# Performance work log

Hardware: AMD Instinct MI355X
Metric: run time of the kernel (lower is better)

Reference implementation:

```python
"""Hybrid diffusion-backbone trunk over latent tokens with an un-noised context prefix.

Inputs:
  x      (BATCH, SEQ, D_MODEL)      noisy latent tokens (flattened GRID_W-wide grid)
  c      (BATCH, D_MODEL)           per-sample conditioning vector (timestep + pooled cond)
  ctx    (BATCH, CTX_LEN, D_MODEL)  context tokens (prefix, no grid)
  c_ctx  (D_MODEL,)                 learned conditioning vector used for context tokens
  per-layer weights stacked on a leading DEPTH axis, final norm gain.
Output:
  (BATCH, SEQ, D_MODEL) latent stream after DEPTH layers and a final RMSNorm.

Each layer: adaLN-modulated RMSNorm -> single combined input projection feeding four
parallel token mixers (bidirectional RG-LRU, 2-D Fourier, multi-scale pooling, short
gated conv) -> per-branch projection to D_MODEL -> per-channel sigmoid-gated sum ->
output projection -> gated residual; then adaLN-modulated RMSNorm -> squared-ReLU MLP
-> gated residual. Context tokens use the same weights, read only context; the RG-LRU
latent scans start from the final context scan state of the same direction.
"""
import jax, jax.numpy as jnp
from jax import lax

D_MODEL = 1024
BATCH = 32
SEQ = 2048
DEPTH = 2

CTX_LEN = 256
GRID_W = 64

D_LRU = 512
LRU_BLOCKS = 8
LRU_BLOCK = D_LRU // LRU_BLOCKS
LRU_CONV = 4
LRU_CONV_LEFT = 2
LRU_C = 8.0
D_FOURIER = 256
D_POOL = 256
POOL_WINDOWS = (2, 4, 8, 16)
POOL_GROUP = D_POOL // len(POOL_WINDOWS)
D_SCONV = 256
SCONV_WIDTH = 3
SCONV_LEFT = 1
N_BRANCH = 4
D_FF = 4 * D_MODEL
N_MOD = 6
EPS = 1e-6

OFF_LRU_X = 0
OFF_LRU_G = OFF_LRU_X + D_LRU
OFF_FOURIER = OFF_LRU_G + D_LRU
OFF_POOL = OFF_FOURIER + D_FOURIER
OFF_SCONV = OFF_POOL + D_POOL
OFF_GATE = OFF_SCONV + 3 * D_SCONV
N_IN = OFF_GATE + N_BRANCH * D_MODEL


def rmsnorm(x, g):
    xf = x.astype(jnp.float32)
    y = xf * lax.rsqrt(jnp.mean(xf * xf, axis=-1, keepdims=True) + EPS)
    return (y * g.astype(jnp.float32)).astype(x.dtype)


def modulate(u, shift, scale):
    return u * (1.0 + scale) + shift


def depthwise_conv(x, w, left):
    k, ch = w.shape
    return lax.conv_general_dilated(
        x, w[:, None, :].astype(x.dtype), window_strides=(1,),
        padding=[(left, k - 1 - left)],
        dimension_numbers=("NWC", "WIO", "NWC"), feature_group_count=ch)


def rglru_bidir(xa, w_a, b_a, w_x, b_x, lam, h0):
    """Two RG-LRU scans (dir 0 forward, dir 1 backward) with separate parameters.
    xa (B, L, D_LRU); w_a, w_x (2, H, bs, bs); b_a, b_x, lam (2, D_LRU); h0 (2, B, D_LRU).
    Returns h (2, B, L, D_LRU) in each direction's scan order (dir 1 is reversed)."""
    bn, length, _ = xa.shape
    xf = xa.astype(jnp.float32)
    xs = jnp.stack([xf, xf[:, ::-1]], axis=0)
    xh = xs.reshape(2, bn, length, LRU_BLOCKS, LRU_BLOCK)
    r = jax.nn.sigmoid(jnp.einsum('dblhi,dhij->dblhj', xh, w_a.astype(jnp.float32))
                       .reshape(2, bn, length, D_LRU) + b_a.astype(jnp.float32)[:, None, None])
    gi = jax.nn.sigmoid(jnp.einsum('dblhi,dhij->dblhj', xh, w_x.astype(jnp.float32))
                        .reshape(2, bn, length, D_LRU) + b_x.astype(jnp.float32)[:, None, None])
    log_a = -LRU_C * r * jax.nn.softplus(-lam.astype(jnp.float32))[:, None, None]
    a = jnp.exp(log_a)
    b = jnp.sqrt(-jnp.expm1(2.0 * log_a)) * (gi * xs)
    b = b.at[:, :, 0].add(a[:, :, 0] * h0)

    def combine(e1, e2):
        a1, b1 = e1
        a2, b2 = e2
        return a1 * a2, a2 * b1 + b2

    _, h = lax.associative_scan(combine, (a, b), axis=2)
    return h


def fourier_mix(u):
    return jnp.fft.fft2(u.astype(jnp.float32), axes=(1, 2), norm="ortho").real.astype(u.dtype)


def multiscale_pool(u, pool_w, pool_scale):
    length = u.shape[2]
    uf = u.astype(jnp.float32)
    cs = jnp.pad(jnp.cumsum(uf, axis=2), ((0, 0), (0, 0), (1, 0), (0, 0)))
    t = jnp.arange(length)
    outs = []
    for gidx, w in enumerate(POOL_WINDOWS):
        lo = jnp.maximum(t - w // 2, 0)
        hi = jnp.minimum(t + w // 2, length)
        sl = slice(gidx * POOL_GROUP, (gidx + 1) * POOL_GROUP)
        csg = cs[..., sl]
        mean = (jnp.take(csg, hi, axis=2) - jnp.take(csg, lo, axis=2)) / (hi - lo).astype(jnp.float32)[:, None]
        outs.append(mean - uf[..., sl])
    p = jnp.concatenate(outs, axis=-1)
    shp = p.shape
    p = jnp.einsum('bnlgi,gij->bnlgj', p.reshape(shp[:-1] + (len(POOL_WINDOWS), POOL_GROUP)),
                   pool_w.astype(jnp.float32)).reshape(shp)
    return (p * pool_scale.astype(jnp.float32)).astype(u.dtype)


def token_mixer(u, pool_rows, h0, w_in, conv_w, conv_b, w_a, b_a, w_x, b_x, lam,
                pool_w, pool_scale, sconv_w, w_br_lru, w_br_fourier, w_br_pool,
                w_br_sconv, w_out):
    """u (B, L, D_MODEL) normalised+modulated tokens of ONE sequence (context or latent).
    Returns mixer output (B, L, D_MODEL) and final RG-LRU states (2, B, D_LRU)."""
    bn, length, _ = u.shape
    z = u @ w_in
    xa = depthwise_conv(z[..., OFF_LRU_X:OFF_LRU_G], conv_w, LRU_CONV_LEFT) + conv_b
    h = rglru_bidir(xa, w_a, b_a, w_x, b_x, lam, h0)
    h_last = h[:, :, -1]
    y_lru = ((h[0] + h[1][:, ::-1]) * jax.nn.gelu(z[..., OFF_LRU_G:OFF_FOURIER].astype(jnp.float32))).astype(u.dtype)
    y_fourier = fourier_mix(z[..., OFF_FOURIER:OFF_POOL])
    zp = z[..., OFF_POOL:OFF_SCONV].reshape(bn, pool_rows, length // pool_rows, D_POOL)
    y_pool = multiscale_pool(zp, pool_w, pool_scale).reshape(bn, length, D_POOL)
    zs = z[..., OFF_SCONV:OFF_GATE]
    gb, gc, hs = zs[..., :D_SCONV], zs[..., D_SCONV:2 * D_SCONV], zs[..., 2 * D_SCONV:]
    y_sconv = gb * depthwise_conv(gc * hs, sconv_w, SCONV_LEFT)
    gates = jax.nn.sigmoid(z[..., OFF_GATE:].reshape(bn, length, N_BRANCH, D_MODEL))
    merged = (gates[:, :, 0] * (y_lru @ w_br_lru)
              + gates[:, :, 1] * (y_fourier @ w_br_fourier)
              + gates[:, :, 2] * (y_pool @ w_br_pool)
              + gates[:, :, 3] * (y_sconv @ w_br_sconv))
    return merged @ w_out, h_last


def sqrelu_mlp(u, w1, w2):
    return jnp.square(jax.nn.relu(u @ w1)) @ w2


def setup_inputs(seed: int = 0) -> dict:
    key = jax.random.key(seed)
    ks = jax.random.split(key, 32)

    def nrm(k, shape, scale):
        return jax.random.normal(k, shape, jnp.float32) * scale

    u_lam = jax.random.uniform(ks[14], (DEPTH, 2, D_LRU), jnp.float32, 0.9, 0.999)
    a_lam = u_lam ** (1.0 / LRU_C)
    return {
        "x": nrm(ks[0], (BATCH, SEQ, D_MODEL), 1.0),
        "c": nrm(ks[1], (BATCH, D_MODEL), 1.0),
        "ctx": nrm(ks[2], (BATCH, CTX_LEN, D_MODEL), 1.0),
        "c_ctx": nrm(ks[3], (D_MODEL,), 1.0),
        "w_mod": nrm(ks[4], (DEPTH, D_MODEL, N_MOD * D_MODEL), 0.5 * D_MODEL ** -0.5),
        "b_mod": nrm(ks[5], (DEPTH, N_MOD * D_MODEL), 0.02),
        "g_norm1": 1.0 + nrm(ks[6], (DEPTH, D_MODEL), 0.02),
        "g_norm2": 1.0 + nrm(ks[7], (DEPTH, D_MODEL), 0.02),
        "w_in": nrm(ks[8], (DEPTH, D_MODEL, N_IN), D_MODEL ** -0.5),
        "lru_conv_w": nrm(ks[9], (DEPTH, LRU_CONV, D_LRU), LRU_CONV ** -0.5),
        "lru_conv_b": nrm(ks[10], (DEPTH, D_LRU), 0.02),
        "lru_w_a": nrm(ks[11], (DEPTH, 2, LRU_BLOCKS, LRU_BLOCK, LRU_BLOCK), LRU_BLOCK ** -0.5),
        "lru_b_a": nrm(ks[12], (DEPTH, 2, D_LRU), 0.1),
        "lru_w_x": nrm(ks[13], (DEPTH, 2, LRU_BLOCKS, LRU_BLOCK, LRU_BLOCK), LRU_BLOCK ** -0.5),
        "lru_b_x": nrm(ks[15], (DEPTH, 2, D_LRU), 0.1),
        "lru_lam": jnp.log(a_lam) - jnp.log1p(-a_lam),
        "pool_w": nrm(ks[16], (DEPTH, len(POOL_WINDOWS), POOL_GROUP, POOL_GROUP), POOL_GROUP ** -0.5),
        "pool_scale": 1.0 + nrm(ks[17], (DEPTH, D_POOL), 0.1),
        "sconv_w": nrm(ks[18], (DEPTH, SCONV_WIDTH, D_SCONV), SCONV_WIDTH ** -0.5),
        "w_br_lru": nrm(ks[19], (DEPTH, D_LRU, D_MODEL), D_LRU ** -0.5),
        "w_br_fourier": nrm(ks[20], (DEPTH, D_FOURIER, D_MODEL), D_FOURIER ** -0.5),
        "w_br_pool": nrm(ks[21], (DEPTH, D_POOL, D_MODEL), D_POOL ** -0.5),
        "w_br_sconv": nrm(ks[22], (DEPTH, D_SCONV, D_MODEL), D_SCONV ** -0.5),
        "w_out": nrm(ks[23], (DEPTH, D_MODEL, D_MODEL), D_MODEL ** -0.5),
        "w_ff1": nrm(ks[24], (DEPTH, D_MODEL, D_FF), D_MODEL ** -0.5),
        "w_ff2": nrm(ks[25], (DEPTH, D_FF, D_MODEL), D_FF ** -0.5),
        "g_final": 1.0 + nrm(ks[26], (D_MODEL,), 0.02),
    }


def reference(x, c, ctx, c_ctx, w_mod, b_mod, g_norm1, g_norm2, w_in, lru_conv_w, lru_conv_b,
              lru_w_a, lru_b_a, lru_w_x, lru_b_x, lru_lam, pool_w, pool_scale, sconv_w,
              w_br_lru, w_br_fourier, w_br_pool, w_br_sconv, w_out, w_ff1, w_ff2, g_final):
    bn = x.shape[0]
    rows = x.shape[1] // GRID_W
    for l in range(DEPTH):
        mixer_params = (w_in[l], lru_conv_w[l], lru_conv_b[l], lru_w_a[l], lru_b_a[l],
                        lru_w_x[l], lru_b_x[l], lru_lam[l], pool_w[l], pool_scale[l], sconv_w[l],
                        w_br_lru[l], w_br_fourier[l], w_br_pool[l], w_br_sconv[l], w_out[l])
        mod = (jax.nn.silu(c) @ w_mod[l] + b_mod[l]).reshape(bn, N_MOD, 1, D_MODEL)
        mod_c = (jax.nn.silu(c_ctx) @ w_mod[l] + b_mod[l]).reshape(N_MOD, D_MODEL)
        uc = modulate(rmsnorm(ctx, g_norm1[l]), mod_c[0], mod_c[1])
        h_zero = jnp.zeros((2, bn, D_LRU), jnp.float32)
        if l < DEPTH - 1:
            yc, h_ctx = token_mixer(uc, 1, h_zero, *mixer_params)
            ctx = ctx + mod_c[2] * yc
            ctx = ctx + mod_c[5] * sqrelu_mlp(
                modulate(rmsnorm(ctx, g_norm2[l]), mod_c[3], mod_c[4]), w_ff1[l], w_ff2[l])
        else:
            xa_c = depthwise_conv(uc @ w_in[l][:, OFF_LRU_X:OFF_LRU_G], lru_conv_w[l], LRU_CONV_LEFT) + lru_conv_b[l]
            h_ctx = rglru_bidir(xa_c, lru_w_a[l], lru_b_a[l], lru_w_x[l], lru_b_x[l], lru_lam[l], h_zero)[:, :, -1]
        ux = modulate(rmsnorm(x, g_norm1[l]), mod[:, 0], mod[:, 1])
        yx, _ = token_mixer(ux, rows, h_ctx, *mixer_params)
        x = x + mod[:, 2] * yx
        x = x + mod[:, 5] * sqrelu_mlp(
            modulate(rmsnorm(x, g_norm2[l]), mod[:, 3], mod[:, 4]), w_ff1[l], w_ff2[l])
    return rmsnorm(x, g_final)
```

## Files before the change

### kernel.hip

```cpp
#include <hip/hip_runtime.h>
#include <hip/hip_cooperative_groups.h>
#include <cstdio>
#include <cstdint>
namespace cg = cooperative_groups;

#ifndef MK_COOP
#define MK_COOP 1
#endif

#define LAS __attribute__((address_space(3)))
typedef unsigned short bf16_t;
typedef short bf16x8 __attribute__((ext_vector_type(8)));
typedef float f32x4 __attribute__((ext_vector_type(4)));
typedef float f32x2 __attribute__((ext_vector_type(2)));
typedef unsigned u32x4 __attribute__((ext_vector_type(4)));
typedef unsigned u32x2 __attribute__((ext_vector_type(2)));

constexpr int NBATCH = 32, SEQ = 2048, CTXL = 256, DM = 1024, DEPTH = 2, DLRU = 512, NIN = 6400, DFF = 4096;
constexpr int NB = 16, NCH = 2;
constexpr int RL = NB * SEQ, RC = NB * CTXL, RT = RL + RC;
constexpr int ZN = 6144, YN = 1280;
constexpr int Z_LG = 512, Z_POOL = 1024, Z_SC = 1280, Z_GATE = 2048;
constexpr int Y_F = 512, Y_POOL = 768, Y_SC = 1024;
constexpr int NSC = 36;
constexpr size_t MiB = 1u << 20;
constexpr size_t WS_CTL = 0, CTL_ZERO_BYTES = 65536;
constexpr size_t WS_MOD = 1 * MiB, WS_WG = 3 * MiB, WS_SUMA = 4 * MiB, WS_SUMH = 7 * MiB, WS_DFTC = 10 * MiB, WS_DFT = 12 * MiB;
constexpr size_t WS_WIN = 28 * MiB, WS_WF = 52 * MiB, WS_WBR = 54 * MiB, WS_WOUT = 60 * MiB, WS_W1 = 64 * MiB, WS_W2 = 80 * MiB;
constexpr size_t WS_CTXW = 96 * MiB, WS_U = 128 * MiB, WS_MRG = 200 * MiB, WS_PT = 272 * MiB, WS_PTC = 304 * MiB, WS_Y = 336 * MiB, WS_Z = 432 * MiB;
constexpr size_t WS_END = WS_Z + (size_t)RT * ZN * 2;
static_assert(WS_END <= 1024 * MiB, "workspace map");
static_assert(WS_Y + (size_t)RT * YN * 2 <= WS_Z && WS_PTC + (size_t)NB * 256 * 4096 * 2 <= WS_Y && WS_MRG + (size_t)RT * DM * 2 <= WS_PT, "workspace map 2");
constexpr int LDS_BYTES = 147456, RING_BYTES = 131072, QSLOT_OFF = LDS_BYTES - 64;
constexpr int NPHASE = 2 + DEPTH * NCH * 9;

__device__ __forceinline__ float bf_lo(unsigned w) { return __uint_as_float(w << 16); }
__device__ __forceinline__ float bf_hi(unsigned w) { return __uint_as_float(w & 0xffff0000u); }
__device__ __forceinline__ unsigned cvt_pk_bf16(float lo, float hi) { unsigned r; asm volatile("v_cvt_pk_bf16_f32 %0, %1, %2" : "=v"(r) : "v"(lo), "v"(hi)); return r; }
__device__ __forceinline__ float sigm(float x) { return __builtin_amdgcn_rcpf(1.0f + __expf(-x)); }
__device__ __forceinline__ float wave_sum(float v) {
#pragma unroll
    for (int o = 1; o < 64; o <<= 1) v += __shfl_xor(v, o);
    return v;
}
#define LDS_WAIT() asm volatile("s_waitcnt lgkmcnt(0)" ::: "memory")

namespace pg8 {
constexpr int BM = 256, BK = 64, HALF = 128, HTB = HALF * BK * 2, STAGE_BYTES = 8 * HTB, NXCD = 8, WGM = 8;
__host__ __device__ __forceinline__ int lds_byte(int r, int c) { const int st = (r >> 4) * 2 + (c >> 5), rr = r & 15, cc = c & 31, ob = rr * 64 + cc * 2; return st * 1024 + (ob ^ (((ob >> 9) & 1) << 5)); }
__host__ __device__ __forceinline__ void stage_rc(int b, int& R, int& C) { const int st = b / 1024, sb = b % 1024, swz = sb ^ (((sb >> 9) & 1) << 5); R = (st >> 1) * 16 + swz / 64; C = (st & 1) * 32 + (swz % 64) / 2; }
__host__ __device__ __forceinline__ int perm32(int rho) { const int n = rho >> 4, i = rho & 15; return 8 * (i >> 2) + 4 * n + (i & 3); }

struct Unit { const char* a; const char* b; char* dst; const char* x0; const char* x1; int nt, seg, ldc; float scale; };
struct Gemm { int lda, ldb; };

__device__ __forceinline__ bool tile_of(long L, int nM, int nN, int& pm, int& pn) {
    const int nwg = nM * nN; if (L >= nwg) return false;
    int wgid = (int)L; { const int q = nwg / NXCD, r = nwg % NXCD, xcd = wgid % NXCD, off = wgid / NXCD; wgid = (xcd < r ? xcd * (q + 1) : r * (q + 1) + (xcd - r) * q) + off; }
    const int nig = WGM * nN, gid = wgid / nig, fm = gid * WGM, gsz = (nM - fm) < WGM ? (nM - fm) : WGM;
    pm = fm + ((wgid % nig) % gsz); pn = (wgid % nig) / gsz; return true;
}

struct EpiBf {
    static constexpr bool PERM = true;
    int act;
    __device__ __forceinline__ bool operator()(f32x4 (&acc)[2][2][4][2], const Unit& u, int wr, int wc, int fr, int fq) const {
        bf16_t* base = (bf16_t*)u.dst + (size_t)(wr * 64 + fr) * u.ldc + wc * 32 + 8 * fq;
        const float sc = u.scale;
#pragma unroll
        for (int ai = 0; ai < 2; ++ai)
#pragma unroll
            for (int m = 0; m < 4; ++m) { bf16_t* rowp = base + (size_t)(ai * HALF + m * 16) * u.ldc;
#pragma unroll
                for (int bj = 0; bj < 2; ++bj) { f32x4 v0 = acc[ai][bj][m][0], v1 = acc[ai][bj][m][1];
                    if (act == 1) {
#pragma unroll
                        for (int e = 0; e < 4; ++e) { const float a = fmaxf(v0[e], 0.f), b = fmaxf(v1[e], 0.f); v0[e] = a * a; v1[e] = b * b; } }
                    v0 = v0 * sc; v1 = v1 * sc;
                    u32x4 w; w.x = cvt_pk_bf16(v0[0], v0[1]); w.y = cvt_pk_bf16(v0[2], v0[3]); w.z = cvt_pk_bf16(v1[0], v1[1]); w.w = cvt_pk_bf16(v1[2], v1[3]);
                    *(u32x4*)(rowp + bj * HALF) = w; } }
        return true;
    }
};
struct EpiRes {
    static constexpr bool PERM = false;
    __device__ __forceinline__ bool operator()(f32x4 (&acc)[2][2][4][2], const Unit& u, int wr, int wc, int fr, int fq) const {
        const float* gv = (const float*)u.x1 + wc * 32 + 4 * fq;
        f32x4 g[2][2];
#pragma unroll
        for (int bj = 0; bj < 2; ++bj)
#pragma unroll
            for (int n = 0; n < 2; ++n) g[bj][n] = *(const f32x4*)(gv + bj * HALF + n * 16);
        const size_t o0 = (size_t)(wr * 64 + fr) * DM + wc * 32 + 4 * fq;
        const float* bs = (const float*)u.x0 + o0; float* od = (float*)u.dst + o0;
#pragma unroll
        for (int ai = 0; ai < 2; ++ai)
#pragma unroll
            for (int m = 0; m < 4; ++m) { const size_t off = (size_t)(ai * HALF + m * 16) * DM;
#pragma unroll
                for (int bj = 0; bj < 2; ++bj)
#pragma unroll
                    for (int n = 0; n < 2; ++n) { const f32x4 b = *(const f32x4*)(bs + off + bj * HALF + n * 16); *(f32x4*)(od + off + bj * HALF + n * 16) = b + g[bj][n] * acc[ai][bj][m][n]; }
                if (m & 1) asm volatile("" ::: "memory"); }
        return true;
    }
};
struct EpiMerge {
    static constexpr bool PERM = true;
    __device__ __forceinline__ bool operator()(f32x4 (&acc)[2][2][4][2], const Unit& u, int wr, int wc, int fr, int fq) const {
        const bf16_t* g0 = (const bf16_t*)u.x0 + (size_t)(wr * 64 + fr) * ZN + wc * 32 + 8 * fq;
        const bool lastseg = (u.seg == 3);
        bf16_t* base = (bf16_t*)u.dst + (size_t)(wr * 64 + fr) * DM + wc * 32 + 8 * fq;
#pragma unroll
        for (int ai = 0; ai < 2; ++ai)
#pragma unroll
            for (int m = 0; m < 4; ++m) { const bf16_t* rp = g0 + (size_t)(ai * HALF + m * 16) * ZN;
#pragma unroll
                for (int bj = 0; bj < 2; ++bj) {
                    const u32x4 ga = *(const u32x4*)(rp + bj * HALF);
                    u32x4 gb = ga; if (!lastseg) gb = *(const u32x4*)(rp + bj * HALF + DM);
                    f32x4 v0 = acc[ai][bj][m][0], v1 = acc[ai][bj][m][1];
#pragma unroll
                    for (int e = 0; e < 4; ++e) {
                        const unsigned wa = ga[e], wb = gb[e];
                        const float a0 = fminf(fmaxf(bf_lo(wa), -30.f), 30.f), a1 = fminf(fmaxf(bf_hi(wa), -30.f), 30.f);
                        const float b0 = fminf(fmaxf(bf_lo(wb), -30.f), 30.f), b1 = fminf(fmaxf(bf_hi(wb), -30.f), 30.f);
                        const float num0 = lastseg ? 1.f : 1.f + __expf(-b0), num1 = lastseg ? 1.f : 1.f + __expf(-b1);
                        const float f0 = num0 * __builtin_amdgcn_rcpf(1.f + __expf(-a0)), f1 = num1 * __builtin_amdgcn_rcpf(1.f + __expf(-a1));
                        if (e < 2) { v0[2 * e] *= f0; v0[2 * e + 1] *= f1; } else { v1[2 * (e - 2)] *= f0; v1[2 * (e - 2) + 1] *= f1; }
                    }
                    acc[ai][bj][m][0] = v0; acc[ai][bj][m][1] = v1;
                    if (lastseg) { u32x4 w; w.x = cvt_pk_bf16(v0[0], v0[1]); w.y = cvt_pk_bf16(v0[2], v0[3]); w.z = cvt_pk_bf16(v1[0], v1[1]); w.w = cvt_pk_bf16(v1[2], v1[3]);
                        *(u32x4*)(base + (size_t)(ai * HALF + m * 16) * DM + bj * HALF) = w; }
                }
                asm volatile("" ::: "memory"); }
        return lastseg;
    }
};

template <class Epi, class Sched>
__device__ __forceinline__ void gemm_phase(LAS unsigned char* lds, const Gemm g, const Sched& S, const Epi& E, const int tid) {
    const int wid = __builtin_amdgcn_readfirstlane(tid >> 6), lane = tid & 63, wr = wid >> 2, wc = wid & 3, fr = lane & 15, fq = lane >> 4;
    unsigned voffA[2], voffB[2];
#pragma unroll
    for (int i = 0; i < 2; ++i) { int R, C; stage_rc(tid * 16 + i * 8192, R, C); const int Rb = Epi::PERM ? ((R & ~31) + perm32(R & 31)) : R;
        voffA[i] = (unsigned)(R * g.lda + C) * 2u; voffB[i] = (unsigned)(Rb * g.ldb + C) * 2u; }
    const size_t kstep = (size_t)(BK * 2);
    const size_t hstepA = (size_t)HALF * g.lda * 2, hstepB = (size_t)HALF * g.ldb * 2;
    const unsigned ldsw = (unsigned)wid * 1024u;
    const int aoff = lds_byte(wr * 64 + fr, fq * 8), boff = lds_byte(wc * 32 + fr, fq * 8);
#define PG8_SA(b, h) (((b) * 2 + (h)) * HTB)
#define PG8_SB(b, h) ((4 + (b) * 2 + (h)) * HTB)
#define PG8_STAGE(bufoff, gbase, voff) do { _Pragma("unroll") for (int _i = 0; _i < 2; ++_i) \
        __builtin_amdgcn_global_load_lds((const unsigned*)((const char*)(gbase) + (voff)[_i]), (LAS unsigned*)(lds + (bufoff) + ldsw + _i * 8192), 16, 0, 0); } while (0)
#define PG8_LDA(dst, b, h) do { _Pragma("unroll") for (int m = 0; m < 4; ++m) _Pragma("unroll") for (int k = 0; k < 2; ++k) dst[m][k] = *(const LAS bf16x8*)(lds + PG8_SA(b, h) + aoff + m * 2048 + k * 1024); } while (0)
#define PG8_LDB(dst, b, h) do { _Pragma("unroll") for (int n = 0; n < 2; ++n) _Pragma("unroll") for (int k = 0; k < 2; ++k) dst[n][k] = *(const LAS bf16x8*)(lds + PG8_SB(b, h) + boff + n * 2048 + k * 1024); } while (0)
#define PG8_MMA(ai, bj, At, Bt) do { __builtin_amdgcn_s_setprio(1); _Pragma("unroll") for (int m = 0; m < 4; ++m) _Pragma("unroll") for (int n = 0; n < 2; ++n) _Pragma("unroll") for (int k = 0; k < 2; ++k) \
        acc[ai][bj][m][n] = __builtin_amdgcn_mfma_f32_16x16x32_bf16(Bt[n][k], At[m][k], acc[ai][bj][m][n], 0, 0, 0); __builtin_amdgcn_s_setprio(0); } while (0)
#define PG8_WAIT_V(n) asm volatile("s_waitcnt vmcnt(" #n ")" ::: "memory")
#define PG8_WAIT_L(n) asm volatile("s_waitcnt lgkmcnt(" #n ")" ::: "memory")
#define PG8_BAR __builtin_amdgcn_s_barrier()
#define PG8_SCHED __builtin_amdgcn_sched_barrier(0)
    Unit cur, nxt; int ui = 0;
    if (!S.next(0, cur)) return;
    f32x4 acc[2][2][4][2];
#pragma unroll
    for (int a = 0; a < 2; ++a)
#pragma unroll
        for (int b = 0; b < 2; ++b)
#pragma unroll
            for (int m = 0; m < 4; ++m)
#pragma unroll
                for (int n = 0; n < 2; ++n) acc[a][b][m][n] = (f32x4){0.f, 0.f, 0.f, 0.f};
    bf16x8 At[4][2], B0[2][2], B1[2][2];
    const char* cA = cur.a; const char* cB = cur.b;
    PG8_STAGE(PG8_SB(0, 0), cB, voffB); PG8_STAGE(PG8_SB(0, 1), cB + hstepB, voffB); PG8_STAGE(PG8_SA(0, 0), cA, voffA); PG8_STAGE(PG8_SA(0, 1), cA + hstepA, voffA);
    if (wr == 1) PG8_BAR;
    PG8_WAIT_V(2); PG8_BAR;
    PG8_STAGE(PG8_SB(1, 0), cB + kstep, voffB); PG8_STAGE(PG8_SA(1, 0), cA + kstep, voffA); PG8_STAGE(PG8_SB(1, 1), cB + hstepB + kstep, voffB);
    PG8_WAIT_V(6); PG8_BAR;
    for (;;) {
        const bool has_next = S.next(ui + 1, nxt);
        const char* nA = has_next ? nxt.a : cA; const char* nB = has_next ? nxt.b : cB;
        const int nt = cur.nt;
        for (int t = 0; t < nt; t += 2) {
            const bool last = (t == nt - 2);
            const char* a1 = cA + (size_t)(t + 1) * kstep;
            const char* a2 = last ? nA : cA + (size_t)(t + 2) * kstep; const char* b2 = last ? nB : cB + (size_t)(t + 2) * kstep;
            const char* a3 = a2 + kstep; const char* b3 = b2 + kstep;
            PG8_LDB(B0, 0, 0); PG8_LDB(B1, 0, 1); PG8_SCHED; PG8_LDA(At, 0, 0); PG8_STAGE(PG8_SA(1, 1), a1 + hstepA, voffA);
            PG8_WAIT_V(8); PG8_WAIT_L(0); PG8_BAR; PG8_MMA(0, 0, At, B0); PG8_MMA(0, 1, At, B1); PG8_BAR; PG8_SCHED;
            PG8_LDA(At, 0, 1); PG8_STAGE(PG8_SB(0, 0), b2, voffB); PG8_STAGE(PG8_SB(0, 1), b2 + hstepB, voffB); PG8_STAGE(PG8_SA(0, 0), a2, voffA);
            PG8_WAIT_V(8); PG8_WAIT_L(0); PG8_BAR; PG8_MMA(1, 0, At, B0); PG8_MMA(1, 1, At, B1); PG8_BAR; PG8_SCHED;
            PG8_LDB(B0, 1, 0); PG8_LDB(B1, 1, 1); PG8_SCHED; PG8_LDA(At, 1, 0); PG8_STAGE(PG8_SA(0, 1), a2 + hstepA, voffA);
            PG8_WAIT_V(8); PG8_WAIT_L(0); PG8_BAR; PG8_MMA(0, 0, At, B0); PG8_MMA(0, 1, At, B1); PG8_BAR; PG8_SCHED;
            PG8_LDA(At, 1, 1); PG8_STAGE(PG8_SB(1, 0), b3, voffB); PG8_STAGE(PG8_SB(1, 1), b3 + hstepB, voffB); PG8_STAGE(PG8_SA(1, 0), a3, voffA);
            PG8_WAIT_V(8); PG8_WAIT_L(0); PG8_BAR; PG8_MMA(1, 0, At, B0); PG8_MMA(1, 1, At, B1); PG8_BAR; PG8_SCHED;
        }
        if (wr == 0) PG8_BAR;
        const bool zero = E(acc, cur, wr, wc, fr, fq);
        if (!has_next) break;
        if (zero) {
#pragma unroll
            for (int a = 0; a < 2; ++a)
#pragma unroll
                for (int b = 0; b < 2; ++b)
#pragma unroll
                    for (int m = 0; m < 4; ++m)
#pragma unroll
                        for (int n = 0; n < 2; ++n) acc[a][b][m][n] = (f32x4){0.f, 0.f, 0.f, 0.f};
        }
        cur = nxt; cA = nA; cB = nB; ++ui;
        if (wr == 1) PG8_BAR;
    }
    PG8_WAIT_V(0);
    PG8_BAR;
#undef PG8_SA
#undef PG8_SB
#undef PG8_STAGE
#undef PG8_LDA
#undef PG8_LDB
#undef PG8_MMA
#undef PG8_WAIT_V
#undef PG8_WAIT_L
#undef PG8_BAR
#undef PG8_SCHED
}
}

struct Args { const float* in[27]; float* out; unsigned char* ws; int ph_lo, ph_hi; };
typedef const __attribute__((address_space(4))) Args* ArgP;
enum { I_X = 0, I_C, I_CTX, I_CCTX, I_WMOD, I_BMOD, I_G1, I_G2, I_WIN, I_CONVW, I_CONVB, I_WA, I_BA, I_WX, I_BX, I_LAM, I_POOLW, I_POOLS, I_SCW,
       I_BRL, I_BRF, I_BRP, I_BRS, I_WOUT, I_FF1, I_FF2, I_GF };

struct Sched {
    int kind, l, ch, G, c;
    ArgP ap;
    __device__ __forceinline__ bool next(int i, pg8::Unit& u) const {
        unsigned char* ws = ap->ws;
        const long L = (long)i * G + c;
        const int nM = (l == 0) ? RT / 256 : RL / 256;
        u.x0 = nullptr; u.x1 = nullptr; u.seg = 0; u.scale = 1.f;
        int pm, pn;
        if (kind == 1) {
            const char* U = (const char*)(ws + WS_U);
            const int nZ = nM * 24;
            long L2 = L - nZ; bool isz = false;
            if (L < nZ) { pg8::tile_of(L, nM, 24, pm, pn); isz = true; }
            else if (l == 1) { if (L2 < 32) { pm = 128 + (int)(L2 >> 1); pn = (int)(L2 & 1); isz = true; } else L2 -= 32; }
            if (isz) {
                u.a = U + (size_t)pm * 256 * DM * 2; u.b = (const char*)(ws + WS_WIN) + ((size_t)l * ZN + (size_t)pn * 256) * DM * 2; u.nt = 16;
                u.dst = (char*)(ws + WS_Z) + ((size_t)pm * 256 * ZN + (size_t)pn * 256) * 2; u.ldc = ZN; return true;
            }
            if (L2 >= 2 * nM) return false;
            const int seg = (int)(L2 & 1), tt = (int)(L2 >> 1);
            u.a = (const char*)(ws + WS_WF) + ((size_t)l * 512 + (size_t)seg * 256) * DM * 2; u.b = U + (size_t)tt * 256 * DM * 2; u.nt = 16; u.ldc = 4096;
            if (tt < 128) u.dst = (char*)(ws + WS_PT) + ((size_t)(tt >> 3) * 256 * 4096 + (size_t)seg * 2048 + (size_t)(tt & 7) * 256) * 2;
            else u.dst = (char*)(ws + WS_PTC) + ((size_t)(tt - 128) * 256 * 4096 + (size_t)seg * 256) * 2;
            return true;
        }
        if (kind == 7) {
            if (!pg8::tile_of(L, nM, 16, pm, pn)) return false;
            u.a = (const char*)(ws + WS_U) + (size_t)pm * 256 * DM * 2; u.b = (const char*)(ws + WS_W1) + ((size_t)l * DFF + (size_t)pn * 256) * DM * 2; u.nt = 16;
            u.dst = (char*)(ws + WS_Z) + ((size_t)pm * 256 * DFF + (size_t)pn * 256) * 2; u.ldc = DFF; return true;
        }
        if (kind == 2) {
            if (L < 128) { const int b_ = (int)(L >> 3), kt = (int)(L & 7);
                u.a = (const char*)(ws + WS_DFT) + (size_t)kt * 256 * 4096 * 2; u.b = (const char*)(ws + WS_PT) + (size_t)b_ * 256 * 4096 * 2; u.nt = 64;
                u.dst = (char*)(ws + WS_Y) + ((size_t)(b_ * SEQ + kt * 256) * YN + Y_F) * 2; u.ldc = YN; u.scale = 0.001381067932004975f  ; return true; }
            if (l == 0 && L < 144) { const int j = (int)L - 128;
                u.a = (const char*)(ws + WS_DFTC); u.b = (const char*)(ws + WS_PTC) + (size_t)j * 256 * 4096 * 2; u.nt = 8;
                u.dst = (char*)(ws + WS_Y) + ((size_t)(RL + j * 256) * YN + Y_F) * 2; u.ldc = YN; u.scale = 1.f / 256.f; return true; }
            return false;
        }
        if (kind == 4) {
            const int seg = i & 3; const long T = (long)(i >> 2) * G + c;
            if (!pg8::tile_of(T, nM, 4, pm, pn)) return false;
            const int coff = seg == 0 ? 0 : (256 + 256 * seg);
            u.a = (const char*)(ws + WS_Y) + ((size_t)pm * 256 * YN + coff) * 2; u.b = (const char*)(ws + WS_WBR) + (((size_t)l * DM + (size_t)pn * 256) * YN + coff) * 2;
            u.nt = seg == 0 ? 8 : 4; u.seg = seg; u.ldc = DM;
            u.dst = (char*)(ws + WS_MRG) + ((size_t)pm * 256 * DM + (size_t)pn * 256) * 2;
            u.x0 = (const char*)(ws + WS_Z) + ((size_t)pm * 256 * ZN + Z_GATE + seg * DM + pn * 256) * 2;
            return true;
        }
        if (!pg8::tile_of(L, nM, 4, pm, pn)) return false;
        if (kind == 5) { u.a = (const char*)(ws + WS_MRG) + (size_t)pm * 256 * DM * 2; u.b = (const char*)(ws + WS_WOUT) + ((size_t)l * DM + (size_t)pn * 256) * DM * 2; u.nt = 16; }
        else { u.a = (const char*)(ws + WS_Z) + (size_t)pm * 256 * DFF * 2; u.b = (const char*)(ws + WS_W2) + ((size_t)l * DM + (size_t)pn * 256) * DFF * 2; u.nt = 64; }
        int bidx; size_t eoff;
        if (pm < 128) { eoff = ((size_t)(ch * RL + pm * 256) * DM + pn * 256) * 4; bidx = ch * NB + (pm >> 3);
// ... 143 lines not shown
__device__ __forceinline__ void final_norm(ArgP A, int G, const int tid) {
    const int lane = tid & 63, wave = tid >> 6;
    const float* gn = A->in[I_GF];
    for (int r = blockIdx.x * 8 + wave; r < NBATCH * SEQ; r += G * 8) {
        float* p = A->out + (size_t)r * DM;
        f32x4 v[4]; float s = 0.f;
#pragma unroll
        for (int j = 0; j < 4; ++j) { v[j] = *(const f32x4*)(p + 4 * (lane + 64 * j)); s += (v[j][0] * v[j][0] + v[j][1] * v[j][1]) + (v[j][2] * v[j][2] + v[j][3] * v[j][3]); }
        const float rstd = 1.0f / sqrtf(wave_sum(s) * (1.f / DM) + 1e-6f);
#pragma unroll
        for (int j = 0; j < 4; ++j) { const int col = 4 * (lane + 64 * j); const f32x4 gg = *(const f32x4*)(gn + col); *(f32x4*)(p + col) = (v[j] * rstd) * gg; }
    }
}

__device__ __forceinline__ void unpack8(const u32x4 w, float (&f)[8]) {
#pragma unroll
    for (int e = 0; e < 4; ++e) { f[2 * e] = bf_lo(w[e]); f[2 * e + 1] = bf_hi(w[e]); }
}
__device__ __forceinline__ u32x4 pack8(const float (&f)[8]) { u32x4 o; o.x = cvt_pk_bf16(f[0], f[1]); o.y = cvt_pk_bf16(f[2], f[3]); o.z = cvt_pk_bf16(f[4], f[5]); o.w = cvt_pk_bf16(f[6], f[7]); return o; }

__device__ __forceinline__ void lru_item(ArgP A, int l, int it, bool pass2, LAS unsigned char* lds, const int tid) {
    const int lane = tid & 63, wid = tid >> 6;
    unsigned char* ws = A->ws;
    const int head = it & 7, rest = it >> 3;
    int sc, bl;
    if (!pass2 || l == 0) { sc = rest % NSC; bl = rest / NSC; } else { sc = 4 + (rest & 31); bl = rest >> 5; }
    const bool isctx = sc < 4; const int c = isctx ? sc : sc - 4, Lseq = isctx ? CTXL : SEQ, rowbase = isctx ? RL + bl * CTXL : bl * SEQ, t0 = c * 64;
    const bf16_t* Z = (const bf16_t*)(ws + WS_Z);
    LAS float* xaf = (LAS float*)lds;
    LAS bf16_t* xab = (LAS bf16_t*)(lds + 17408);
    LAS float* hbuf = (LAS float*)(lds + 32768);
    {
        const int t = tid >> 3, i8 = (tid & 7) * 8, tok = t0 + t, Cc = head * 64 + i8;
        float acc[8];
        { const f32x4 b0 = *(const f32x4*)(A->in[I_CONVB] + l * DLRU + Cc), b1 = *(const f32x4*)(A->in[I_CONVB] + l * DLRU + Cc + 4);
#pragma unroll
          for (int e = 0; e < 4; ++e) { acc[e] = b0[e]; acc[4 + e] = b1[e]; } }
#pragma unroll
        for (int k = 0; k < 4; ++k) { const int tt = tok + k - 2;
            if (tt >= 0 && tt < Lseq) { float z[8]; unpack8(*(const u32x4*)(Z + (size_t)(rowbase + tt) * ZN + Cc), z);
                const float* cw = A->in[I_CONVW] + (size_t)(l * 4 + k) * DLRU + Cc; const f32x4 c0 = *(const f32x4*)cw, c1 = *(const f32x4*)(cw + 4);
#pragma unroll
                for (int e = 0; e < 4; ++e) { acc[e] += z[e] * c0[e]; acc[4 + e] += z[4 + e] * c1[e]; } } }
        *(LAS f32x4*)(xaf + t * 68 + i8) = (f32x4){acc[0], acc[1], acc[2], acc[3]}; *(LAS f32x4*)(xaf + t * 68 + i8 + 4) = (f32x4){acc[4], acc[5], acc[6], acc[7]};
        *(LAS u32x4*)(xab + t * 72 + i8) = pack8(acc);
    }
    __syncthreads();
    {
        const int d = wid >> 2, g = wid & 3, fr = lane & 15, fq = lane >> 4;
        const bf16_t* wb = (const bf16_t*)(ws + WS_WG) + ((size_t)((l * 8 + head) * 256 + d * 128 + 16 * g + fr)) * 64 + 8 * fq;
        bf16x8 wR[2], wG[2];
#pragma unroll
        for (int ks = 0; ks < 2; ++ks) { wR[ks] = *(const bf16x8*)(wb + 32 * ks); wG[ks] = *(const bf16x8*)(wb + 64 * 64 + 32 * ks); }
        const int cb = head * 64 + 16 * g + 4 * fq;
        const f32x4 ba = *(const f32x4*)(A->in[I_BA] + (l * 2 + d) * DLRU + cb), bxv = *(const f32x4*)(A->in[I_BX] + (l * 2 + d) * DLRU + cb), lam = *(const f32x4*)(A->in[I_LAM] + (l * 2 + d) * DLRU + cb);
        f32x4 sp8;
#pragma unroll
        for (int e = 0; e < 4; ++e) sp8[e] = 8.0f * log1pf(__expf(-lam[e]));
        const int p = (d == 0) ? sc : (isctx ? 3 - c : 4 + 31 - c);
        float* SA = (float*)(ws + WS_SUMA) + ((size_t)(bl * 2 + d) * NSC) * DLRU + cb; float* SH = (float*)(ws + WS_SUMH) + ((size_t)(bl * 2 + d) * NSC) * DLRU + cb;
        f32x4 hin = (f32x4){0.f, 0.f, 0.f, 0.f}, Atot = (f32x4){1.f, 1.f, 1.f, 1.f}, Htot = (f32x4){0.f, 0.f, 0.f, 0.f};
        if (pass2) for (int pp = 0; pp < p; ++pp) { const f32x4 a4 = *(const f32x4*)(SA + (size_t)pp * DLRU), h4 = *(const f32x4*)(SH + (size_t)pp * DLRU); hin = a4 * hin + h4; }
        const int lastl = (lane & 48) | (d ? 0 : 15);
#pragma unroll
        for (int q = 0; q < 4; ++q) { const int tt = d ? 3 - q : q;
            f32x4 aR = (f32x4){0.f, 0.f, 0.f, 0.f}, aG = (f32x4){0.f, 0.f, 0.f, 0.f};
#pragma unroll
            for (int ks = 0; ks < 2; ++ks) { const bf16x8 bfrag = *(const LAS bf16x8*)(xab + (16 * tt + fr) * 72 + 8 * fq + 32 * ks);
                aR = __builtin_amdgcn_mfma_f32_16x16x32_bf16(wR[ks], bfrag, aR, 0, 0, 0); aG = __builtin_amdgcn_mfma_f32_16x16x32_bf16(wG[ks], bfrag, aG, 0, 0, 0); }
            const f32x4 xv = *(const LAS f32x4*)(xaf + (16 * tt + fr) * 68 + 16 * g + 4 * fq);
            f32x4 hv;
#pragma unroll
            for (int e = 0; e < 4; ++e) {
                const float r = sigm(aR[e] + ba[e]), gi = sigm(aG[e] + bxv[e]);
                const float la = -r * sp8[e], a = __expf(la), x2 = -2.0f * la;
                const float om = x2 < 0.1f ? x2 * (1.0f - x2 * (0.5f - x2 * (0.16666667f - x2 * 0.041666668f))) : 1.0f - a * a;
                float Av = a, Bv = sqrtf(om) * gi * xv[e];
#pragma unroll
                for (int off = 1; off < 16; off <<= 1) { const int src = d ? lane + off : lane - off; const float Ap = __shfl(Av, src), Bp = __shfl(Bv, src);
                    const bool valid = d ? (fr + off < 16) : (fr >= off); if (valid) { Bv = Av * Bp + Bv; Av = Av * Ap; } }
                if (pass2) { const float h = Av * hin[e] + Bv; hv[e] = h; hin[e] = __shfl(h, lastl); }
                else { const float AT = __shfl(Av, lastl), BT = __shfl(Bv, lastl); Htot[e] = AT * Htot[e] + BT; Atot[e] = Atot[e] * AT; }
            }
            if (pass2) *(LAS f32x4*)(hbuf + ((d * 64 + 16 * tt + fr) * 68 + 16 * g + 4 * fq)) = hv;
        }
        if (!pass2 && fr == 0) { *(f32x4*)(SA + (size_t)p * DLRU) = Atot; *(f32x4*)(SH + (size_t)p * DLRU) = Htot; }
    }
    if (pass2) {
        __syncthreads();
        const int t = tid >> 3, i8 = (tid & 7) * 8, tok = t0 + t, Cc = head * 64 + i8;
        float zg[8]; unpack8(*(const u32x4*)(Z + (size_t)(rowbase + tok) * ZN + Z_LG + Cc), zg);
        const f32x4 h00 = *(const LAS f32x4*)(hbuf + t * 68 + i8), h01 = *(const LAS f32x4*)(hbuf + t * 68 + i8 + 4), h10 = *(const LAS f32x4*)(hbuf + (64 + t) * 68 + i8), h11 = *(const LAS f32x4*)(hbuf + (64 + t) * 68 + i8 + 4);
        float y[8];
#pragma unroll
        for (int e = 0; e < 8; ++e) { const float hs = e < 4 ? h00[e & 3] + h10[e & 3] : h01[e & 3] + h11[e & 3]; const float x = zg[e];
            const float u2 = 1.5957691216057308f * (x + 0.044715f * x * x * x);
            y[e] = hs * x * sigm(u2); }
        *(u32x4*)((bf16_t*)(ws + WS_Y) + (size_t)(rowbase + tok) * YN + Cc) = pack8(y);
    }
}

__device__ __forceinline__ void seg_decode(int it, int& rowbase, int& s0, int& lob, int& hib, int& Lseq) {
    if (it < 512) { const int bl = it >> 5, sg = it & 31; rowbase = bl * SEQ; s0 = sg * 64; lob = s0; hib = s0 + 64; Lseq = SEQ; }
    else { const int j = it - 512, bl = j >> 2, q = j & 3; rowbase = RL + bl * CTXL; s0 = q * 64; lob = 0; hib = CTXL; Lseq = CTXL; }
}
__device__ __forceinline__ void pool_item(ArgP A, int it, LAS unsigned char* lds, const int tid) {
    unsigned char* ws = A->ws;
    int rowbase, s0, lob, hib, Lseq; seg_decode(it, rowbase, s0, lob, hib, Lseq);
    const bf16_t* Z = (const bf16_t*)(ws + WS_Z);
    LAS float* tile = (LAS float*)lds;
    { const int rr = tid >> 5, c8 = (tid & 31) * 8;
#pragma unroll
      for (int ps = 0; ps < 5; ++ps) { const int jr = ps * 16 + rr, tok = s0 - 8 + jr;
          if (tok >= lob && tok < hib) { float z[8]; unpack8(*(const u32x4*)(Z + (size_t)(rowbase + tok) * ZN + Z_POOL + c8), z);
              *(LAS f32x4*)(tile + jr * 256 + c8) = (f32x4){z[0], z[1], z[2], z[3]}; *(LAS f32x4*)(tile + jr * 256 + c8 + 4) = (f32x4){z[4], z[5], z[6], z[7]}; } } }
    __syncthreads();
    const int chn = tid & 255, half = tid >> 8, w2 = 1 << (chn >> 6);
    bf16_t* Y = (bf16_t*)(ws + WS_Y);
    for (int t = half * 32; t < half * 32 + 32; ++t) { const int tok = s0 + t; const int lo = max(tok - w2, lob), hi = min(tok + w2, hib);
        float s = 0.f; for (int j = lo; j < hi; ++j) s += tile[(j - s0 + 8) * 256 + chn];
        const float pv = s / (float)(hi - lo) - tile[(t + 8) * 256 + chn];
        Y[(size_t)(rowbase + tok) * YN + Y_POOL + chn] = (bf16_t)(cvt_pk_bf16(pv, 0.f) & 0xffffu); }
}
__device__ __forceinline__ void sconv_item(ArgP A, int l, int it, const int tid) {
    unsigned char* ws = A->ws;
    int rowbase, s0, lob, hib, Lseq; seg_decode(it, rowbase, s0, lob, hib, Lseq);
    const bf16_t* Z = (const bf16_t*)(ws + WS_Z);
    const int c8 = (tid & 31) * 8, tr = tid >> 5;
    const float* sw = A->in[I_SCW] + (size_t)l * 3 * 256 + c8;
#pragma unroll
    for (int ps = 0; ps < 4; ++ps) { const int tok = s0 + ps * 16 + tr; float acc[8];
#pragma unroll
        for (int e = 0; e < 8; ++e) acc[e] = 0.f;
#pragma unroll
        for (int dt = -1; dt <= 1; ++dt) { const int tt = tok + dt;
            if (tt >= 0 && tt < Lseq) { float gc[8], hs[8]; const bf16_t* zr = Z + (size_t)(rowbase + tt) * ZN + Z_SC + c8; unpack8(*(const u32x4*)(zr + 256), gc); unpack8(*(const u32x4*)(zr + 512), hs);
                const f32x4 w0 = *(const f32x4*)(sw + (dt + 1) * 256), w1 = *(const f32x4*)(sw + (dt + 1) * 256 + 4);
#pragma unroll
                for (int e = 0; e < 4; ++e) { acc[e] += gc[e] * hs[e] * w0[e]; acc[4 + e] += gc[4 + e] * hs[4 + e] * w1[e]; } } }
        float gb[8]; unpack8(*(const u32x4*)(Z + (size_t)(rowbase + tok) * ZN + Z_SC + c8), gb);
#pragma unroll
        for (int e = 0; e < 8; ++e) acc[e] *= gb[e];
        *(u32x4*)((bf16_t*)(ws + WS_Y) + (size_t)(rowbase + tok) * YN + Y_SC + c8) = pack8(acc); }
}

__device__ __forceinline__ int fetch_item(unsigned* ctr, LAS unsigned char* lds, const int tid) {
    LAS unsigned* slot = (LAS unsigned*)(lds + QSLOT_OFF);
    __syncthreads();
    if (tid == 0) *slot = atomicAdd(ctr, 1u);
    __syncthreads();
    return (int)*slot;
}

template <bool COOP>
__global__ void __launch_bounds__(512, 2) fwd_kernel(Args Aparam) {
    extern __shared__ __attribute__((aligned(16))) unsigned char lds_raw[];
    LAS unsigned char* lds = (LAS unsigned char*)lds_raw;
    const int G = gridDim.x;
    ArgP A = (ArgP)__builtin_amdgcn_kernarg_segment_ptr();
    const int ph_lo = A->ph_lo, ph_hi = A->ph_hi;
    for (int ph = ph_lo; ph < ph_hi; ++ph) {
        asm volatile("" : "+s"(A));
        int tid = threadIdx.x; asm volatile("" : "+v"(tid));
        unsigned* ctl = (unsigned*)(A->ws + WS_CTL);
        if (ph == 0) p0_prologue(A, lds, G, tid);
        else if (ph == NPHASE - 1) final_norm(A, G, tid);
        else {
            const int q = ph - 1, k = q % 9, lc = q / 9, l = lc >> 1, ch = lc & 1;
            if (k == 0 || k == 6) norm_phase(A, l, ch, k == 6, G, tid);
            else if (k == 3) {
                const int total = (l == 0) ? NB * NSC * 8 : NB * 32 * 8;
                for (;;) { const int it = fetch_item(ctl + 64 * ph, lds, tid); if (it >= total) break; lru_item(A, l, it, true, lds, tid); }
            } else {
                Sched S; S.kind = k; S.l = l; S.ch = ch; S.G = G; S.c = (int)blockIdx.x; S.ap = A;
                pg8::Gemm g; g.lda = (k == 2 || k == 8) ? 4096 : (k == 4 ? YN : DM); g.ldb = g.lda;
                if (k == 1 || k == 2 || k == 7) { pg8::EpiBf E; E.act = (k == 7) ? 1 : 0; pg8::gemm_phase<pg8::EpiBf, Sched>(lds, g, S, E, tid); }
                else if (k == 4) { pg8::EpiMerge E; pg8::gemm_phase<pg8::EpiMerge, Sched>(lds, g, S, E, tid); }
                else { pg8::EpiRes E; pg8::gemm_phase<pg8::EpiRes, Sched>(lds, g, S, E, tid); }
                if (k == 2) {
                    const int nseg = (l == 0) ? 576 : 512, n1 = NB * NSC * 8, total = n1 + 2 * nseg;
                    for (;;) { const int it = fetch_item(ctl + 64 * ph, lds, tid); if (it >= total) break;
                        if (it < n1) lru_item(A, l, it, false, lds, tid);
                        else if (it < n1 + nseg) pool_item(A, it - n1, lds, tid);
                        else sconv_item(A, l, it - n1 - nseg, tid); }
                }
            }
        }
        if (ph + 1 < ph_hi) { if constexpr (COOP) { cg::this_grid().sync(); } }
    }
}

extern "C" void kernel_launch(void* const* d_in, const int* in_sizes, int n_in, void* d_out, int out_size, void* d_ws, size_t ws_size, hipStream_t stream) {
    static int grid = 0;
    if (grid == 0) {
        if (n_in != 27 || out_size != NBATCH * SEQ * DM || ws_size < WS_END) { fprintf(stderr, "kernel_launch: unexpected shapes (n_in %d out %d ws %zu)\n", n_in, out_size, ws_size); grid = -1; return; }
        int dev = 0, cus = 0, per_cu = 0;
        hipGetDevice(&dev); hipDeviceGetAttribute(&cus, hipDeviceAttributeMultiprocessorCount, dev);
        hipFuncSetAttribute((const void*)fwd_kernel<true>, hipFuncAttributeMaxDynamicSharedMemorySize, LDS_BYTES);
        hipFuncSetAttribute((const void*)fwd_kernel<false>, hipFuncAttributeMaxDynamicSharedMemorySize, LDS_BYTES);
        hipOccupancyMaxActiveBlocksPerMultiprocessor(&per_cu, (const void*)fwd_kernel<true>, 512, LDS_BYTES);
        (void)hipGetLastError();
        if (per_cu < 1) per_cu = 1;
        grid = cus * 1;
        if (grid <= 0) grid = 256;
    }
    if (grid < 0) return;
    hipMemsetAsync((char*)d_ws + WS_CTL, 0, CTL_ZERO_BYTES, stream);
    Args a{};
    for (int i = 0; i < 27; ++i) a.in[i] = (const float*)d_in[i];
    a.out = (float*)d_out; a.ws = (unsigned char*)d_ws;
#if MK_COOP
    a.ph_lo = 0; a.ph_hi = NPHASE;
    void* args[] = {&a};
    hipError_t e = hipLaunchCooperativeKernel((const void*)fwd_kernel<true>, dim3(grid), dim3(512), args, LDS_BYTES, stream);
    if (e != hipSuccess) fprintf(stderr, "cooperative launch failed: %s (grid %d)\n", hipGetErrorString(e), grid);
#else
    for (int ph = 0; ph < NPHASE; ++ph) { a.ph_lo = ph; a.ph_hi = ph + 1; hipLaunchKernelGGL(fwd_kernel<false>, dim3(grid), dim3(512), LDS_BYTES, stream, a); }
#endif
}
```

Baseline: 9.426 ms.

## Replace cooperative grid sync with hierarchical per-XCD atomic barrier

Adds a two-level barrier. Blocks first count arrivals within their XCD, and one leader per XCD then joins a top-level counter before releasing its local waiters. This replaces cg::this_grid().sync() for every phase after the first, with the aim of cutting grid-wide synchronisation cost across the many phases. The merge epilogue is also restructured to batch its gate loads across two m-rows before computing, so loads overlap. The new barrier relies on hand-rolled atomics, fences and spin timeouts, and on the control words in the workspace being zeroed, so it adds correctness risk.

```diff
diff --git a/kernel.hip b/kernel.hip
--- a/kernel.hip
+++ b/kernel.hip
@@ -107,34 +107,40 @@
 };
 struct EpiMerge {
     static constexpr bool PERM = true;
-    __device__ __forceinline__ bool operator()(f32x4 (&acc)[2][2][4][2], const Unit& u, int wr, int wc, int fr, int fq) const {
+    __device__ __forceinline__ void apply(const bool LAST, f32x4 (&acc)[2][2][4][2], const Unit& u, int wr, int wc, int fr, int fq) const {
         const bf16_t* g0 = (const bf16_t*)u.x0 + (size_t)(wr * 64 + fr) * ZN + wc * 32 + 8 * fq;
-        const bool lastseg = (u.seg == 3);
         bf16_t* base = (bf16_t*)u.dst + (size_t)(wr * 64 + fr) * DM + wc * 32 + 8 * fq;
-#pragma unroll
-        for (int ai = 0; ai < 2; ++ai)
-#pragma unroll
-            for (int m = 0; m < 4; ++m) { const bf16_t* rp = g0 + (size_t)(ai * HALF + m * 16) * ZN;
-#pragma unroll
-                for (int bj = 0; bj < 2; ++bj) {
-                    const u32x4 ga = *(const u32x4*)(rp + bj * HALF);
-                    u32x4 gb = ga; if (!lastseg) gb = *(const u32x4*)(rp + bj * HALF + DM);
+        const int gboff = LAST ? 0 : DM;
+#pragma unroll
+        for (int am = 0; am < 4; ++am) { const int ai = am >> 1, m0 = (am & 1) * 2;
+            u32x4 ga[2][2], gb[2][2];
+#pragma unroll
+            for (int mm = 0; mm < 2; ++mm)
+#pragma unroll
+                for (int bj = 0; bj < 2; ++bj) { const bf16_t* rp = g0 + (size_t)(ai * HALF + (m0 + mm) * 16) * ZN + bj * HALF; ga[mm][bj] = *(const u32x4*)rp; gb[mm][bj] = *(const u32x4*)(rp + gboff); }
+#pragma unroll
+            for (int mm = 0; mm < 2; ++mm)
+#pragma unroll
+                for (int bj = 0; bj < 2; ++bj) { const int m = m0 + mm;
                     f32x4 v0 = acc[ai][bj][m][0], v1 = acc[ai][bj][m][1];
 #pragma unroll
                     for (int e = 0; e < 4; ++e) {
-                        const unsigned wa = ga[e], wb = gb[e];
+                        const unsigned wa = ga[mm][bj][e];
                         const float a0 = fminf(fmaxf(bf_lo(wa), -30.f), 30.f), a1 = fminf(fmaxf(bf_hi(wa), -30.f), 30.f);
-                        const float b0 = fminf(fmaxf(bf_lo(wb), -30.f), 30.f), b1 = fminf(fmaxf(bf_hi(wb), -30.f), 30.f);
-                        const float num0 = lastseg ? 1.f : 1.f + __expf(-b0), num1 = lastseg ? 1.f : 1.f + __expf(-b1);
+                        const unsigned wb = gb[mm][bj][e]; const float b0 = fminf(fmaxf(bf_lo(wb), -30.f), 30.f), b1 = fminf(fmaxf(bf_hi(wb), -30.f), 30.f);
+                        const float num0 = LAST ? 1.f : 1.f + __expf(-b0), num1 = LAST ? 1.f : 1.f + __expf(-b1);
                         const float f0 = num0 * __builtin_amdgcn_rcpf(1.f + __expf(-a0)), f1 = num1 * __builtin_amdgcn_rcpf(1.f + __expf(-a1));
                         if (e < 2) { v0[2 * e] *= f0; v0[2 * e + 1] *= f1; } else { v1[2 * (e - 2)] *= f0; v1[2 * (e - 2) + 1] *= f1; }
                     }
                     acc[ai][bj][m][0] = v0; acc[ai][bj][m][1] = v1;
-                    if (lastseg) { u32x4 w; w.x = cvt_pk_bf16(v0[0], v0[1]); w.y = cvt_pk_bf16(v0[2], v0[3]); w.z = cvt_pk_bf16(v1[0], v1[1]); w.w = cvt_pk_bf16(v1[2], v1[3]);
+                    if (LAST) { u32x4 w; w.x = cvt_pk_bf16(v0[0], v0[1]); w.y = cvt_pk_bf16(v0[2], v0[3]); w.z = cvt_pk_bf16(v1[0], v1[1]); w.w = cvt_pk_bf16(v1[2], v1[3]);
                         *(u32x4*)(base + (size_t)(ai * HALF + m * 16) * DM + bj * HALF) = w; }
                 }
-                asm volatile("" ::: "memory"); }
-        return lastseg;
+            asm volatile("" ::: "memory");
+        }
+    }
+    __device__ __forceinline__ bool operator()(f32x4 (&acc)[2][2][4][2], const Unit& u, int wr, int wc, int fr, int fq) const {
+        const bool last = (u.seg == 3); apply(last, acc, u, wr, wc, fr, fq); return last;
     }
 };
 
@@ -584,6 +590,68 @@
     return (int)*slot;
 }
 
+
+#define XB_TMO      128
+#define XB_XCNT(j)  (256  + 64 * (j))
+#define XB_XSUB(j)  (1280 + 64 * (j))
+#define XB_XGEN(j)  (2304 + 64 * (j))
+#define XB_TOP      3328
+#define XB_TOPGEN   3392
+#define XCD_BAR_WORDS 3456
+#define XB_SPIN_CAP (1u << 22)
+__device__ __forceinline__ unsigned xb_ld(unsigned* p)              { return __hip_atomic_load(p, __ATOMIC_RELAXED, __HIP_MEMORY_SCOPE_AGENT); }
+__device__ __forceinline__ unsigned xb_add(unsigned* p, unsigned v) { return __hip_atomic_fetch_add(p, v, __ATOMIC_RELAXED, __HIP_MEMORY_SCOPE_AGENT); }
+__device__ __forceinline__ unsigned xb_xcc_id() { return (unsigned)__builtin_amdgcn_s_getreg((3 << 11) | 20) & 0xFu; }
+#define XB_SPIN(cond, bar) do { unsigned _sp = 0; while (cond) { __builtin_amdgcn_s_sleep(1); \
+    if ((++_sp & 255u) == 0u) { if (xb_ld(&(bar)[XB_TMO])) break; if (_sp > XB_SPIN_CAP) { atomicAdd(&(bar)[XB_TMO], 1u); break; } } } } while (0)
+struct XcdBarrier { unsigned* bar; unsigned x; volatile LAS unsigned* st; };
+__device__ __forceinline__ XcdBarrier xcd_barrier_post(unsigned* bar, volatile LAS unsigned* st) {
+    XcdBarrier b; b.bar = bar; b.x = xb_xcc_id(); b.st = st;
+    if (threadIdx.x == 0) (void)xb_add(&bar[XB_XCNT(b.x)], 1u);
+    return b;
+}
+__device__ __forceinline__ void xcd_barrier_complete(unsigned* bar, unsigned x, unsigned& nloc, unsigned& nx) {
+    const unsigned G = gridDim.x * gridDim.y * gridDim.z;
+    unsigned sum, cnt, mine, sp = 0u;
+    for (;;) {
+        sum = 0u; cnt = 0u; mine = 0u;
+#pragma unroll
+        for (unsigned j = 0; j < 16; ++j) { const unsigned c = xb_ld(&bar[XB_XCNT(j)]); sum += c; cnt += (c > 0u) ? 1u : 0u; mine = (j == x) ? c : mine; }
+        if (sum == G) break;
+        __builtin_amdgcn_s_sleep(1);
+        if ((++sp & 255u) == 0u) { if (xb_ld(&bar[XB_TMO])) break; if (sp > XB_SPIN_CAP) { atomicAdd(&bar[XB_TMO], 1u); break; } }
+    }
+    nloc = mine > 0u ? mine : 1u; nx = cnt > 0u ? cnt : 1u;
+}
+__device__ __forceinline__ void xcd_barrier(const XcdBarrier& b) {
+    asm volatile("s_waitcnt vmcnt(0)" ::: "memory");
+    __syncthreads();
+    if (threadIdx.x == 0) {
+        unsigned* bar = b.bar;
+        __builtin_amdgcn_s_waitcnt(0);
+        unsigned nloc = b.st[0], nx = b.st[1];
+        if (nloc == 0u) { xcd_barrier_complete(bar, b.x, nloc, nx); b.st[0] = nloc; b.st[1] = nx; }
+        const unsigned old = xb_add(&bar[XB_XSUB(b.x)], 1u);
+        const unsigned gen = old / nloc;
+        if (old + 1u == (gen + 1u) * nloc) {
+            __builtin_amdgcn_fence(__ATOMIC_RELEASE, "agent");
+            asm volatile("s_waitcnt vmcnt(0)" ::: "memory");
+            const unsigned og = xb_add(&bar[XB_TOP], 1u);
+            const unsigned tg = og / nx;
+            if (og + 1u == (tg + 1u) * nx) xb_add(&bar[XB_TOPGEN], 1u);
+            else XB_SPIN(xb_ld(&bar[XB_TOPGEN]) == tg, bar);
+            __builtin_amdgcn_fence(__ATOMIC_ACQUIRE, "agent");
+            xb_add(&bar[XB_XGEN(b.x)], 1u);
+            asm volatile("s_waitcnt vmcnt(0)" ::: "memory");
+        } else {
+            XB_SPIN(xb_ld(&bar[XB_XGEN(b.x)]) == gen, bar);
+            __builtin_amdgcn_fence(__ATOMIC_ACQUIRE, "agent");
+            asm volatile("s_waitcnt vmcnt(0)" ::: "memory");
+        }
+    }
+    __syncthreads();
+}
+
 template <bool COOP>
 __global__ void __launch_bounds__(512, 2) fwd_kernel(Args Aparam) {
     extern __shared__ __attribute__((aligned(16))) unsigned char lds_raw[];
@@ -591,6 +659,12 @@
     const int G = gridDim.x;
     ArgP A = (ArgP)__builtin_amdgcn_kernarg_segment_ptr();
     const int ph_lo = A->ph_lo, ph_hi = A->ph_hi;
+    XcdBarrier xbar; xbar.bar = nullptr; xbar.x = 0; xbar.st = (volatile LAS unsigned*)(lds + QSLOT_OFF + 16);
+    if constexpr (COOP) {
+        if (threadIdx.x < 2) xbar.st[threadIdx.x] = 0u;
+        __syncthreads();
+        xbar = xcd_barrier_post((unsigned*)(A->ws + WS_CTL) + 8192, xbar.st);
+    }
     for (int ph = ph_lo; ph < ph_hi; ++ph) {
         asm volatile("" : "+s"(A));
         int tid = threadIdx.x; asm volatile("" : "+v"(tid));
@@ -618,7 +692,7 @@
                 }
             }
         }
-        if (ph + 1 < ph_hi) { if constexpr (COOP) { cg::this_grid().sync(); } }
+        if (ph + 1 < ph_hi) { if constexpr (COOP) { if (ph == 0) cg::this_grid().sync(); else xcd_barrier(xbar); } }
     }
 }
 
```

New measurement: 8.674 ms. 1.09x faster.
